# Kernel tuning notes

Hardware: AMD Instinct MI355X
Metric: run time of the kernel (lower is better)

## Reference

```python
"""Hybrid decoder trunk: two Hymba-style parallel-head-group layers.

Each layer: pre-RMSNorm -> ONE combined input projection whose columns are
partitioned between (A) a sliding-window grouped-query attention head group
(window 128, QK-norm, T5 relative-position bias shared across layers, learned
per-head attention sinks, banded 128-query blocks) and (B) a Mamba-2 SSD head
group (depthwise causal conv on x/B/C, grouped B/C, chunked scan, gated
RMSNorm with SiLU(z)). Head-group outputs are concatenated and mapped by ONE
output projection into the residual stream. Then pre-RMSNorm -> dense
squared-ReLU MLP (4 * D_MODEL) -> residual.

Inputs: x (BATCH, SEQ, D_MODEL) float32 plus per-layer parameters stacked on a
leading DEPTH axis and one shared relative-position bias table (32, 8).
Output: (BATCH, SEQ, D_MODEL).
"""
import math
import jax, jax.numpy as jnp
from jax import lax

D_MODEL = 1024
BATCH = 8
SEQ = 2048
DEPTH = 2

HEAD_DIM = 64
N_Q_HEADS = 8
N_KV_HEADS = 2
WINDOW = 128
BLOCK = 128
N_BUCKETS = 32
MAX_DISTANCE = 128
SSM_HEADS = 8
SSM_HEAD_DIM = 64
SSM_GROUPS = 2
SSM_STATE = 128
CONV_WIDTH = 4
CHUNK = 128
D_FF = 4 * D_MODEL

D_ATTN = N_Q_HEADS * HEAD_DIM
D_KV = N_KV_HEADS * HEAD_DIM
D_SSM = SSM_HEADS * SSM_HEAD_DIM
D_BC = SSM_GROUPS * SSM_STATE
D_CONV = D_SSM + 2 * D_BC
D_MIX = D_ATTN + D_SSM
D_IN = D_ATTN + 2 * D_KV + D_SSM + D_CONV + SSM_HEADS
SPLITS = [D_ATTN, D_ATTN + D_KV, D_ATTN + 2 * D_KV, D_ATTN + 2 * D_KV + D_SSM,
          D_ATTN + 2 * D_KV + D_SSM + D_CONV]
EPS = 1e-6


def rms_norm(x, g):
    xf = x.astype(jnp.float32)
    y = xf * lax.rsqrt(jnp.mean(jnp.square(xf), axis=-1, keepdims=True) + EPS)
    return (y * g.astype(jnp.float32)).astype(x.dtype)


def t5_causal_bucket(dist):
    max_exact = N_BUCKETS // 2
    d_f = jnp.maximum(dist, 1).astype(jnp.float32)
    large = max_exact + (jnp.log(d_f / max_exact) / math.log(MAX_DISTANCE / max_exact)
                         * (N_BUCKETS - max_exact)).astype(jnp.int32)
    large = jnp.minimum(large, N_BUCKETS - 1)
    return jnp.where(dist < max_exact, dist, large)


def band_bias_and_mask(rel_bias, n_blocks):
    qi = jnp.arange(BLOCK)[:, None]
    kj = jnp.arange(2 * BLOCK)[None, :]
    dist = qi + BLOCK - kj
    in_window = (dist >= 0) & (dist < WINDOW)
    bucket = t5_causal_bucket(jnp.clip(dist, 0, None))
    bias = jnp.transpose(rel_bias[bucket], (2, 0, 1))
    key_pos = jnp.arange(n_blocks)[:, None] * BLOCK + kj - BLOCK
    mask = in_window[None] & (key_pos >= 0)[:, None, :]
    return bias, mask


def sliding_window_attention(q, k, v, q_gain, k_gain, sinks, bias, mask):
    b, s = q.shape[:2]
    nb = s // BLOCK
    g = N_Q_HEADS // N_KV_HEADS
    q = rms_norm(q.reshape(b, s, N_Q_HEADS, HEAD_DIM), q_gain)
    k = rms_norm(k.reshape(b, s, N_KV_HEADS, HEAD_DIM), k_gain)
    v = v.reshape(b, s, N_KV_HEADS, HEAD_DIM)
    qb = q.reshape(b, nb, BLOCK, N_KV_HEADS, g, HEAD_DIM)

    def band(t):
        t = t.reshape(b, nb, BLOCK, N_KV_HEADS, HEAD_DIM)
        prev = jnp.pad(t, ((0, 0), (1, 0), (0, 0), (0, 0), (0, 0)))[:, :-1]
        return jnp.concatenate([prev, t], axis=2)

    kb, vb = band(k), band(v)
    scores = jnp.einsum('bnqhgd,bnkhd->bnhgqk', qb, kb).astype(jnp.float32) * (HEAD_DIM ** -0.5)
    scores = scores + bias.reshape(N_KV_HEADS, g, BLOCK, 2 * BLOCK).astype(jnp.float32)
    scores = jnp.where(mask[None, :, None, None], scores, -jnp.inf)
    sink = jnp.broadcast_to(sinks.reshape(N_KV_HEADS, g, 1, 1).astype(jnp.float32),
                            scores.shape[:-1] + (1,))
    probs = jax.nn.softmax(jnp.concatenate([scores, sink], axis=-1), axis=-1)[..., :-1]
    out = jnp.einsum('bnhgqk,bnkhd->bnqhgd', probs.astype(v.dtype), vb)
    return out.reshape(b, s, D_ATTN)


def causal_depthwise_conv(u, w, bias):
    out = lax.conv_general_dilated(u, w[:, None, :], window_strides=(1,),
                                   padding=[(CONV_WIDTH - 1, 0)],
                                   dimension_numbers=('NWC', 'WIO', 'NWC'),
                                   feature_group_count=u.shape[-1])
    return out + bias


def ssd_mixer(z, xbc, dt_raw, conv_w, conv_b, dt_bias, a_log, d_skip, norm_g):
    f32 = jnp.float32
    b, s = z.shape[:2]
    nc = s // CHUNK
    r = SSM_HEADS // SSM_GROUPS
    xbc = jax.nn.silu(causal_depthwise_conv(xbc, conv_w, conv_b))
    xs, bm, cm = jnp.split(xbc, [D_SSM, D_SSM + D_BC], axis=-1)
    xs = xs.astype(f32).reshape(b, nc, CHUNK, SSM_GROUPS, r, SSM_HEAD_DIM)
    bm = bm.astype(f32).reshape(b, nc, CHUNK, SSM_GROUPS, SSM_STATE)
    cm = cm.astype(f32).reshape(b, nc, CHUNK, SSM_GROUPS, SSM_STATE)
    dt = jax.nn.softplus(dt_raw.astype(f32) + dt_bias.astype(f32)).reshape(b, nc, CHUNK, SSM_GROUPS, r)
    a = -jnp.exp(a_log.astype(f32)).reshape(SSM_GROUPS, r)
    a_cs = jnp.cumsum(dt * a, axis=2)
    xdt = xs * dt[..., None]
    li = jnp.arange(CHUNK)
    causal = (li[:, None] >= li[None, :])[:, :, None, None]
    seg = a_cs[:, :, :, None] - a_cs[:, :, None, :]
    decay = jnp.exp(jnp.where(causal, seg, -jnp.inf))
    cb = jnp.einsum('bclgn,bcsgn->bclsg', cm, bm)
    y_diag = jnp.einsum('bclsgr,bcsgrp->bclgrp', cb[..., None] * decay, xdt)
    decay_to_end = jnp.exp(a_cs[:, :, -1:] - a_cs)
    states = jnp.einsum('bclgn,bclgr,bclgrp->bcgrpn', bm, decay_to_end, xdt)
    chunk_decay = jnp.exp(a_cs[:, :, -1])

    def step(h, inp):
        st, dec = inp
        return h * dec[..., None, None] + st, h

    h0 = jnp.zeros((b, SSM_GROUPS, r, SSM_HEAD_DIM, SSM_STATE), f32)
    _, prev = lax.scan(step, h0, (jnp.moveaxis(states, 1, 0), jnp.moveaxis(chunk_decay, 1, 0)))
    prev = jnp.moveaxis(prev, 0, 1)
    y_off = jnp.einsum('bclgn,bcgrpn,bclgr->bclgrp', cm, prev, jnp.exp(a_cs))
    y = y_diag + y_off + xs * d_skip.astype(f32).reshape(SSM_GROUPS, r)[:, :, None]
    y = y.reshape(b, s, D_SSM) * jax.nn.silu(z.astype(f32))
    yg = y.reshape(b, s, SSM_GROUPS, D_SSM // SSM_GROUPS)
    yg = yg * lax.rsqrt(jnp.mean(jnp.square(yg), axis=-1, keepdims=True) + EPS)
    y = yg.reshape(b, s, D_SSM) * norm_g.astype(f32)
    return y.astype(z.dtype)


def setup_inputs(seed: int = 0) -> dict:
    key = jax.random.key(seed)
    ks = jax.random.split(key, 20)
    nrm = jax.random.normal
    dt0 = jnp.exp(jax.random.uniform(ks[9], (DEPTH, SSM_HEADS), minval=math.log(1e-3), maxval=math.log(1e-1)))
    return {
        "x": nrm(ks[0], (BATCH, SEQ, D_MODEL), jnp.float32),
        "mix_norm_g": 1.0 + 0.01 * nrm(ks[1], (DEPTH, D_MODEL), jnp.float32),
        "w_in": nrm(ks[2], (DEPTH, D_MODEL, D_IN), jnp.float32) * D_MODEL ** -0.5,
        "q_gain": 1.0 + 0.01 * nrm(ks[3], (DEPTH, HEAD_DIM), jnp.float32),
        "k_gain": 1.0 + 0.01 * nrm(ks[4], (DEPTH, HEAD_DIM), jnp.float32),
        "sinks": 0.5 * nrm(ks[5], (DEPTH, N_Q_HEADS), jnp.float32),
        "rel_bias": 0.1 * nrm(ks[6], (N_BUCKETS, N_Q_HEADS), jnp.float32),
        "conv_w": nrm(ks[7], (DEPTH, CONV_WIDTH, D_CONV), jnp.float32) * CONV_WIDTH ** -0.5,
        "conv_b": 0.01 * nrm(ks[8], (DEPTH, D_CONV), jnp.float32),
        "dt_bias": dt0 + jnp.log(-jnp.expm1(-dt0)),
        "a_log": jnp.log(jax.random.uniform(ks[10], (DEPTH, SSM_HEADS), minval=1.0, maxval=16.0)),
        "d_skip": 1.0 + 0.01 * nrm(ks[11], (DEPTH, SSM_HEADS), jnp.float32),
        "ssm_norm_g": 1.0 + 0.01 * nrm(ks[12], (DEPTH, D_SSM), jnp.float32),
        "w_out": nrm(ks[13], (DEPTH, D_MIX, D_MODEL), jnp.float32) * D_MIX ** -0.5,
        "mlp_norm_g": 1.0 + 0.01 * nrm(ks[14], (DEPTH, D_MODEL), jnp.float32),
        "w_up": nrm(ks[15], (DEPTH, D_MODEL, D_FF), jnp.float32) * D_MODEL ** -0.5,
        "w_down": nrm(ks[16], (DEPTH, D_FF, D_MODEL), jnp.float32) * D_FF ** -0.5,
    }


def reference(x, mix_norm_g, w_in, q_gain, k_gain, sinks, rel_bias, conv_w, conv_b,
              dt_bias, a_log, d_skip, ssm_norm_g, w_out, mlp_norm_g, w_up, w_down):
    bias, mask = band_bias_and_mask(rel_bias, x.shape[1] // BLOCK)
    for l in range(DEPTH):
        h = rms_norm(x, mix_norm_g[l])
        proj = h @ w_in[l]
        q, k, v, z, xbc, dt_raw = jnp.split(proj, SPLITS, axis=-1)
        attn = sliding_window_attention(q, k, v, q_gain[l], k_gain[l], sinks[l], bias, mask)
        ssm = ssd_mixer(z, xbc, dt_raw, conv_w[l], conv_b[l], dt_bias[l], a_log[l],
                        d_skip[l], ssm_norm_g[l])
        x = x + jnp.concatenate([attn, ssm], axis=-1) @ w_out[l]
        h = rms_norm(x, mlp_norm_g[l])
        x = x + jnp.square(jax.nn.relu(h @ w_up[l])) @ w_down[l]
    return x
```

## Files before the change

kernel.hip:

```cpp
#include <hip/hip_runtime.h>
#include <cstdio>
#include <cstdint>
#define PROBE_REP 0


namespace pg8 {
#define PG8_LAS __attribute__((address_space(3)))
#define PG8_GAS __attribute__((address_space(1)))
typedef unsigned short bf16_t;
typedef short bf16x8 __attribute__((ext_vector_type(8)));
typedef float f32x4 __attribute__((ext_vector_type(4)));
typedef unsigned u32x4 __attribute__((ext_vector_type(4)));
constexpr int BM = 256, BK = 64, HALF = 128, HTB = HALF * BK * 2  , STAGE_BYTES = 8 * HTB, NXCD = 8, WGM = 8;

__host__ __device__ __forceinline__ int lds_byte(int r, int c) { const int st = (r >> 4) * 2 + (c >> 5), rr = r & 15, cc = c & 31, ob = rr * 64 + cc * 2; return st * 1024 + (ob ^ (((ob >> 9) & 1) << 5)); }
__host__ __device__ __forceinline__ void stage_rc(int b, int& R, int& C) { const int st = b / 1024, sb = b % 1024, swz = sb ^ (((sb >> 9) & 1) << 5); R = (st >> 1) * 16 + swz / 64; C = (st & 1) * 32 + (swz % 64) / 2; }
__host__ __device__ __forceinline__ int perm32(int rho) { const int n = rho >> 4, i = rho & 15; return 8 * (i >> 2) + 4 * n + (i & 3); }

struct Unit { int pm, pn; };
struct Gemm { const PG8_GAS bf16_t* A; const PG8_GAS bf16_t* Bt; int M, N, K, lda; };

struct StaticOrder {
    int nM, nN, nwg, G, c;
    __host__ __device__ void init(int M, int N, int G_, int c_) { nM = M / BM; nN = N / BM; nwg = nM * nN; G = G_; c = c_; }
// ... 434 lines not shown
    __syncthreads();
}
__device__ __forceinline__ void rstd_prepass(Frame& F, const pg8::GroupOrder& S, LAS float* tab) {
    const GAS float* SSQ = (const GAS float*)FWS(WS_SSQ) + (size_t)F.b * SEQ * 16;
    pg8::Unit u;
    for (int i = 0; i < 4 && S.next(i, u); ++i) {
        const int r = F.tid >> 1, h = F.tid & 1;
        const GAS f32x4* p = (const GAS f32x4*)(SSQ + (size_t)(u.pm * 256 + r) * 16 + h * 8);
        const f32x4 a = p[0], b = p[1];
        float s = (a.x + a.y) + (a.z + a.w) + (b.x + b.y) + (b.z + b.w);
        s += shx(s, 1, F.lane);
        if (h == 0) tab[i * 256 + r] = 1.0f / sqrtf(s * (1.0f / D) + EPS);
    }
    LDS_WAIT(); __syncthreads();
}
__device__ __forceinline__ int t5_bucket(int d) {
    if (d < 16) return d;
    return 16 + (d >= 19) + (d >= 21) + (d >= 24) + (d >= 27) + (d >= 31) + (d >= 35) + (d >= 40) + (d >= 46) + (d >= 52) + (d >= 59) + (d >= 67) + (d >= 77) + (d >= 87) + (d >= 99) + (d >= 113);
}
__device__ __forceinline__ void ld8(const GAS bf16* p, float (&v)[8]) {
    const v4u w = *(const GAS v4u*)p;
    v[0] = bflo(w.x); v[1] = bfhi(w.x); v[2] = bflo(w.y); v[3] = bfhi(w.y); v[4] = bflo(w.z); v[5] = bfhi(w.z); v[6] = bflo(w.w); v[7] = bfhi(w.w);
}
typedef short bf16x8_t __attribute__((ext_vector_type(8)));
typedef float f32x16 __attribute__((ext_vector_type(16)));
constexpr float LOG2E = 1.4426950408889634f;
__device__ __forceinline__ unsigned pkbf(float lo, float hi) { return pg8::cvt_pk_bf16(lo, hi); }
__device__ __forceinline__ int crow32(int i, int hh) { return (i & 3) + 8 * (i >> 2) + 4 * hh; }
__device__ __forceinline__ float silu_fast(float v) { return v * __builtin_amdgcn_rcpf(1.0f + __builtin_amdgcn_exp2f(-v * LOG2E)); }
__device__ __forceinline__ void unpk8(const v4u w, float (&v)[8]) {
    v[0] = bflo(w.x); v[1] = bfhi(w.x); v[2] = bflo(w.y); v[3] = bfhi(w.y); v[4] = bflo(w.z); v[5] = bfhi(w.z); v[6] = bflo(w.w); v[7] = bfhi(w.w);
}

constexpr int AT_KS = 0, AT_KSTRIDE = 144, AT_VT = 36864, AT_VSTRIDE = 520, AT_BIAS = AT_VT + 64 * AT_VSTRIDE, AT_BN = 192, AT_END = AT_BIAS + 4 * AT_BN * 4;
static_assert(AT_END <= RING_BYTES, "attention LDS");
__device__ __forceinline__ void attn_fast(Frame& F, int L, bool dummy = false) {
    GAS bf16* PROJ = (GAS bf16*)FB(BO_PROJ);
    const GAS float* qg = FIN(I_QG) + L * 64; const GAS float* kg = FIN(I_KG) + L * 64; const GAS float* sinks = FIN(I_SINK) + L * 8; const GAS float* rel_bias = FIN(I_RELB);
    LAS unsigned char* Ks = F.lds + AT_KS; LAS unsigned char* Vt = F.lds + AT_VT; LAS float* biasR = (LAS float*)(F.lds + AT_BIAS);
    const int tid = F.tid, lane = F.lane, wave = F.wave, q = lane & 31, hh = lane >> 5;
    const int unit = F.li, kvh = unit >> 4, qb = unit & 15, m0 = qb * 128;
    const int gi = wave >> 1, qh = wave & 1, hq = kvh * 4 + gi;
    v4u qraw[2][4];
#pragma unroll
    for (int s = 0; s < 2; ++s)
#pragma unroll
        for (int d0 = 0; d0 < 4; ++d0) qraw[s][d0] = *(const GAS v4u*)(PROJ + (size_t)(m0 + 64 * qh + 32 * s + q) * PP + CQ + hq * 64 + d0 * 16 + hh * 8);
    v4u kwv[4], vwv[4];
#pragma unroll
    for (int i = 0; i < 4; ++i) { const int c = tid + NTHREADS * i, key = c >> 3, part = c & 7; const bool valid = (qb > 0) || (key >= 128); const unsigned msk = valid ? 0xffffffffu : 0u;
        const GAS bf16* kp = PROJ + (size_t)(valid ? m0 + key - 128 : 0) * PP + CK + kvh * 64 + part * 8;
        v4u a_ = *(const GAS v4u*)kp, b_ = *(const GAS v4u*)(kp + (CV - CK));
        a_.x &= msk; a_.y &= msk; a_.z &= msk; a_.w &= msk; b_.x &= msk; b_.y &= msk; b_.z &= msk; b_.w &= msk; kwv[i] = a_; vwv[i] = b_; }
    const f32x4 kg0 = *(const GAS f32x4*)(kg + (tid & 7) * 8), kg1 = *(const GAS f32x4*)(kg + (tid & 7) * 8 + 4);
    f32x4 qgv[4][2];
#pragma unroll
    for (int d0 = 0; d0 < 4; ++d0) { qgv[d0][0] = *(const GAS f32x4*)(qg + d0 * 16 + hh * 8); qgv[d0][1] = *(const GAS f32x4*)(qg + d0 * 16 + hh * 8 + 4); }
    const float sinkv = sinks[hq];
    float bent[2];
#pragma unroll
    for (int k = 0; k < 2; ++k) { const int x = tid + NTHREADS * k, g_ = x / AT_BN, xx = x - g_ * AT_BN; const bool ok = (x < 4 * AT_BN) && (xx >= 32) && (xx < 160);
        const float v = rel_bias[t5_bucket(ok ? 159 - xx : 0) * 8 + kvh * 4 + (ok ? g_ : 0)]; bent[k] = ok ? v * LOG2E : 0.f; }
    __syncthreads();
    biasR[tid] = bent[0]; if (tid + NTHREADS < 4 * AT_BN) biasR[tid + NTHREADS] = bent[1];
#pragma unroll
    for (int i = 0; i < 4; ++i) {
        const int c = tid + NTHREADS * i, key = c >> 3, part = c & 7;
        const v4u kw = kwv[i], vw = vwv[i];
        float kv[8]; unpk8(kw, kv);
        float ss = 0.f;
#pragma unroll
        for (int e = 0; e < 8; ++e) ss += kv[e] * kv[e];
        ss += shx(ss, 1, lane); ss += shx(ss, 2, lane); ss += shx(ss, 4, lane);
        const float rk = __builtin_amdgcn_rsqf(ss * (1.0f / 64.0f) + EPS);
        const f32x4 g0 = kg0, g1 = kg1;
        v4u ko; ko.x = pkbf(kv[0] * rk * g0.x, kv[1] * rk * g0.y); ko.y = pkbf(kv[2] * rk * g0.z, kv[3] * rk * g0.w); ko.z = pkbf(kv[4] * rk * g1.x, kv[5] * rk * g1.y); ko.w = pkbf(kv[6] * rk * g1.z, kv[7] * rk * g1.w);
        *(LAS v4u*)(Ks + key * AT_KSTRIDE + part * 16) = ko;
        LAS unsigned short* vt = (LAS unsigned short*)(Vt + (part * 8) * AT_VSTRIDE + key * 2);
        vt[0 * (AT_VSTRIDE / 2)] = (unsigned short)(vw.x & 0xffffu); vt[1 * (AT_VSTRIDE / 2)] = (unsigned short)(vw.x >> 16);
        vt[2 * (AT_VSTRIDE / 2)] = (unsigned short)(vw.y & 0xffffu); vt[3 * (AT_VSTRIDE / 2)] = (unsigned short)(vw.y >> 16);
        vt[4 * (AT_VSTRIDE / 2)] = (unsigned short)(vw.z & 0xffffu); vt[5 * (AT_VSTRIDE / 2)] = (unsigned short)(vw.z >> 16);
        vt[6 * (AT_VSTRIDE / 2)] = (unsigned short)(vw.w & 0xffffu); vt[7 * (AT_VSTRIDE / 2)] = (unsigned short)(vw.w >> 16);
    }
    LDS_WAIT(); __syncthreads();
    const float sink2 = sinkv * LOG2E;
    const LAS float* bb = biasR + gi * AT_BN + 31 - q + 4 * hh;
    const int qm = q - 4 * hh;
#pragma unroll
    for (int s = 0; s < 2; ++s) {
        const int a = 64 * qh + 32 * s;
        GAS bf16* qrow = PROJ + (size_t)(m0 + a + q) * PP + CQ + hq * 64;
        float qv[4][8]; float ss = 0.f;
#pragma unroll
        for (int d0 = 0; d0 < 4; ++d0) { unpk8(qraw[s][d0], qv[d0]);
#pragma unroll
            for (int e = 0; e < 8; ++e) ss += qv[d0][e] * qv[d0][e]; }
        ss += shx(ss, 32, lane);
        const float rq = __builtin_amdgcn_rsqf(ss * (1.0f / 64.0f) + EPS) * (0.125f * LOG2E);
        bf16x8_t qf[4];
#pragma unroll
        for (int d0 = 0; d0 < 4; ++d0) { const f32x4 g0 = qgv[d0][0], g1 = qgv[d0][1];
            v4u w; w.x = pkbf(qv[d0][0] * rq * g0.x, qv[d0][1] * rq * g0.y); w.y = pkbf(qv[d0][2] * rq * g0.z, qv[d0][3] * rq * g0.w);
            w.z = pkbf(qv[d0][4] * rq * g1.x, qv[d0][5] * rq * g1.y); w.w = pkbf(qv[d0][6] * rq * g1.z, qv[d0][7] * rq * g1.w);
            qf[d0] = __builtin_bit_cast(bf16x8_t, w); }
        const int kt_lo = (qb == 0) ? 4 - (a >> 5) : 0;
        f32x16 S[5]; float mx = sink2;
#pragma unroll
        for (int kt = 0; kt < 5; ++kt) { f32x16 acc = {};
#pragma unroll
            for (int d0 = 0; d0 < 4; ++d0) { const bf16x8_t kf = *(const LAS bf16x8_t*)(Ks + (a + 32 * kt + q) * AT_KSTRIDE + d0 * 32 + hh * 16);
                acc = __builtin_amdgcn_mfma_f32_32x32x16_bf16(kf, qf[d0], acc, 0, 0, 0); }
            if (kt < kt_lo) {
#pragma unroll
                for (int i = 0; i < 16; ++i) acc[i] = -INFINITY;
            } else {
#pragma unroll
                for (int i = 0; i < 16; ++i) { const int t0 = (i & 3) + 8 * (i >> 2); float v = acc[i] + bb[32 * kt + t0];
                    if (kt == 0) v = fminf(v, (t0 > qm) ? INFINITY : -INFINITY);
                    if (kt == 4) v = fminf(v, (t0 <= qm) ? INFINITY : -INFINITY);
                    acc[i] = v; mx = fmaxf(mx, v); } }
            S[kt] = acc; }
        mx = fmaxf(mx, shx(mx, 32, lane));
        float lsum = 0.f; bf16x8_t pf[5][2];
#pragma unroll
        for (int kt = 0; kt < 5; ++kt) {
#pragma unroll
            for (int i = 0; i < 16; ++i) { const float p = __builtin_amdgcn_exp2f(S[kt][i] - mx); S[kt][i] = p; lsum += p; }
#pragma unroll
            for (int s2 = 0; s2 < 2; ++s2) { v4u w; w.x = pkbf(S[kt][8 * s2 + 0], S[kt][8 * s2 + 1]); w.y = pkbf(S[kt][8 * s2 + 2], S[kt][8 * s2 + 3]);
                w.z = pkbf(S[kt][8 * s2 + 4], S[kt][8 * s2 + 5]); w.w = pkbf(S[kt][8 * s2 + 6], S[kt][8 * s2 + 7]); pf[kt][s2] = __builtin_bit_cast(bf16x8_t, w); } }
        lsum += shx(lsum, 32, lane);
        lsum += __builtin_amdgcn_exp2f(sink2 - mx);
        f32x16 O[2] = {{}, {}};
#pragma unroll
        for (int kt = 0; kt < 5; ++kt)
#pragma unroll
            for (int s2 = 0; s2 < 2; ++s2)
#pragma unroll
                for (int db = 0; db < 2; ++db) { const LAS unsigned char* vb = Vt + (32 * db + q) * AT_VSTRIDE + (a + 32 * kt + 16 * s2 + 4 * hh) * 2;
                    const v2u lo = *(const LAS v2u*)vb, hi2 = *(const LAS v2u*)(vb + 16); v4u w; w.x = lo.x; w.y = lo.y; w.z = hi2.x; w.w = hi2.y;
                    O[db] = __builtin_amdgcn_mfma_f32_32x32x16_bf16(__builtin_bit_cast(bf16x8_t, w), pf[kt][s2], O[db], 0, 0, 0); }
        const float inv = __builtin_amdgcn_rcpf(lsum);
#pragma unroll
        for (int db = 0; db < 2; ++db)
#pragma unroll
            for (int g4 = 0; g4 < 4; ++g4) { v2u w; w.x = pkbf(O[db][4 * g4] * inv, O[db][4 * g4 + 1] * inv); w.y = pkbf(O[db][4 * g4 + 2] * inv, O[db][4 * g4 + 3] * inv);
                GAS bf16* orow = dummy ? (GAS bf16*)FB(BO_PREV) + (size_t)(m0 + a + q) * 512 + hq * 64 : qrow;
                *(GAS v2u*)(orow + 32 * db + 8 * g4 + 4 * hh) = w; }
    }
}

constexpr size_t WS_DTV = 3 * MiB + 512 * 1024;
constexpr int SD_ROW = 272, SD_XT = 264;
template <int NR> struct Raw8 { v4u u[NR + 3]; };
template <int NR> struct Raw4 { v2u u[NR + 3]; };
struct ConvW8 { f32x4 w[4][2], b[2]; };
struct ConvW4 { f32x4 w[4], b; };
template <int NR> __device__ __forceinline__ void conv_load(Raw8<NR>& R, const GAS bf16* PROJ, int m0, int c, int l0, int col0) {
#pragma unroll
    for (int i = 0; i < NR + 3; ++i) { const int row = l0 - 3 + i; const bool ok = (c > 0) || (row >= 0); const unsigned msk = ok ? 0xffffffffu : 0u;
        v4u x = *(const GAS v4u*)(PROJ + (size_t)(m0 + (ok ? row : 0)) * PP + col0); x.x &= msk; x.y &= msk; x.z &= msk; x.w &= msk; R.u[i] = x; }
}
template <int NR> __device__ __forceinline__ void conv_load(Raw4<NR>& R, const GAS bf16* PROJ, int m0, int c, int l0, int col0) {
#pragma unroll
    for (int i = 0; i < NR + 3; ++i) { const int row = l0 - 3 + i; const bool ok = (c > 0) || (row >= 0); const unsigned msk = ok ? 0xffffffffu : 0u;
        v2u x = *(const GAS v2u*)(PROJ + (size_t)(m0 + (ok ? row : 0)) * PP + col0); x.x &= msk; x.y &= msk; R.u[i] = x; }
}
__device__ __forceinline__ void convw_load(ConvW8& W, const GAS float* cw, const GAS float* cb) {
#pragma unroll
    for (int k = 0; k < 4; ++k) { W.w[k][0] = *(const GAS f32x4*)(cw + k * 1024); W.w[k][1] = *(const GAS f32x4*)(cw + k * 1024 + 4); }
    W.b[0] = *(const GAS f32x4*)cb; W.b[1] = *(const GAS f32x4*)(cb + 4);
}
__device__ __forceinline__ void convw_load(ConvW4& W, const GAS float* cw, const GAS float* cb) {
#pragma unroll
    for (int k = 0; k < 4; ++k) W.w[k] = *(const GAS f32x4*)(cw + k * 1024);
    W.b = *(const GAS f32x4*)cb;
}
template <int NR> __device__ __forceinline__ void conv_row(const Raw8<NR>& R, const ConvW8& W, int r, float (&out)[8]) {
    float acc[8];
#pragma unroll
    for (int e = 0; e < 8; ++e) acc[e] = W.b[e >> 2][e & 3];
#pragma unroll
    for (int k = 0; k < 4; ++k) { float u[8]; unpk8(R.u[r + k], u);
#pragma unroll
        for (int e = 0; e < 8; ++e) acc[e] += W.w[k][e >> 2][e & 3] * u[e]; }
#pragma unroll
    for (int e = 0; e < 8; ++e) out[e] = silu_fast(acc[e]);
}
template <int NR> __device__ __forceinline__ void conv_row(const Raw4<NR>& R, const ConvW4& W, int r, float (&out)[4]) {
    float acc[4];
#pragma unroll
    for (int e = 0; e < 4; ++e) acc[e] = W.b[e];
#pragma unroll
    for (int k = 0; k < 4; ++k) { const v2u x = R.u[r + k]; const float u[4] = {bflo(x.x), bfhi(x.x), bflo(x.y), bfhi(x.y)};
#pragma unroll
        for (int e = 0; e < 4; ++e) acc[e] += W.w[k][e] * u[e]; }
#pragma unroll
    for (int e = 0; e < 4; ++e) out[e] = silu_fast(acc[e]);
}
constexpr int S1_BMT = 0, S1_XW = 34816, S1_DT = S1_XW + 4 * 64 * SD_ROW, S1_ACS = S1_DT + 2048, S1_WT = S1_ACS + 2048, S1_END = S1_WT + 64;
static_assert(S1_END <= RING_BYTES, "SSD part 1 LDS");
__device__ __forceinline__ void ssd_states(Frame& F, int L) {
    const GAS bf16* PROJ = (const GAS bf16*)FB(BO_PROJ);
    const GAS float* conv_w = FIN(I_CONVW) + (size_t)L * 4 * 1024; const GAS float* conv_b = FIN(I_CONVB) + L * 1024;
    const GAS float* dt_bias = FIN(I_DTB) + L * 8; const GAS float* a_log = FIN(I_ALOG) + L * 8;
    const GAS float* DTRAW = (const GAS float*)FWS(WS_DTRAW) + (size_t)F.b * SEQ * 8; GAS float* ACS = (GAS float*)FWS(WS_ACS) + (size_t)F.b * SEQ * 8;
    GAS float* DTV = (GAS float*)FWS(WS_DTV) + (size_t)F.b * SEQ * 8; GAS float* CHDEC = (GAS float*)FWS(WS_CHDEC) + F.b * 128;
    GAS float* STATES = (GAS float*)FB(BO_STATES);
    LAS unsigned char* BmT = F.lds + S1_BMT; LAS unsigned char* XW = F.lds + S1_XW;
    LAS float* dt_l = (LAS float*)(F.lds + S1_DT); LAS float* acs_l = (LAS float*)(F.lds + S1_ACS); LAS float* wt = (LAS float*)(F.lds + S1_WT);
    const int wave = F.wave, unit = F.li, c = unit >> 1, g = unit & 1, m0 = c * 128;
    int tid = F.tid; asm volatile("" : "+v"(tid));
    int lane = tid & 63, q = lane & 31, hh = lane >> 5;
    const int xcg = tid & 31, xl0 = (tid >> 5) * 8, xcol = CX + g * 256 + xcg * 8;
    const int bcg = tid & 15, bl0 = (tid >> 4) * 4, bcol = CBM + g * 128 + bcg * 8;
    Raw8<8> xr; ConvW8 xw; Raw8<4> br; ConvW8 bw;
    conv_load(xr, PROJ, m0, c, xl0, xcol); convw_load(xw, conv_w + (xcol - CX), conv_b + (xcol - CX));
    conv_load(br, PROJ, m0, c, bl0, bcol); convw_load(bw, conv_w + (bcol - CX), conv_b + (bcol - CX));
    const int ar = tid >> 7, al = tid & 127, ahead = 4 * g + ar;
    const float dtraw = DTRAW[(size_t)(m0 + al) * 8 + ahead], dtb = dt_bias[ahead], alog = a_log[ahead];
    __syncthreads();
    { const float dtv = softplus_f(dtraw + dtb);
      float v = dtv * (-expf(alog));
#pragma unroll
      for (int o = 1; o < 64; o <<= 1) { const float t = shup(v, o, lane); if (lane >= o) v += t; }
      if (lane == 63) wt[wave] = v;
      LDS_WAIT(); __syncthreads();
      if (wave & 1) v += wt[wave - 1];
      dt_l[tid] = dtv; acs_l[tid] = v; ACS[(size_t)(m0 + al) * 8 + ahead] = v; DTV[(size_t)(m0 + al) * 8 + ahead] = dtv;
      if (al == 127) CHDEC[c * 8 + ahead] = expf(v); }
#pragma unroll
    for (int r = 0; r < 4; ++r) { float o[8]; conv_row(br, bw, r, o);
#pragma unroll
        for (int e = 0; e < 8; e += 2) { const unsigned w = pkbf(o[e], o[e + 1]);
            *(LAS unsigned short*)(BmT + (bcg * 8 + e) * SD_ROW + (bl0 + r) * 2) = (unsigned short)(w & 0xffffu); *(LAS unsigned short*)(BmT + (bcg * 8 + e + 1) * SD_ROW + (bl0 + r) * 2) = (unsigned short)(w >> 16); } }
    LDS_WAIT(); __syncthreads();
    { const int r4 = xcg >> 3, p0 = (xcg & 7) * 8; const float aend = acs_l[r4 * 128 + 127];
#pragma unroll
      for (int r = 0; r < 8; ++r) { float o[8]; conv_row(xr, xw, r, o); const int l = xl0 + r;
          const float sc = dt_l[r4 * 128 + l] * __builtin_amdgcn_exp2f((aend - acs_l[r4 * 128 + l]) * LOG2E);
#pragma unroll
          for (int e = 0; e < 8; e += 2) { const unsigned w = pkbf(o[e] * sc, o[e + 1] * sc);
              *(LAS unsigned short*)(XW + (r4 * 64 + p0 + e) * SD_ROW + l * 2) = (unsigned short)(w & 0xffffu); *(LAS unsigned short*)(XW + (r4 * 64 + p0 + e + 1) * SD_ROW + l * 2) = (unsigned short)(w >> 16); } } }
    LDS_WAIT(); __syncthreads();
    asm volatile("" : "+v"(tid)); lane = tid & 63; q = lane & 31; hh = lane >> 5;
    { const int r4 = wave >> 1, nt0 = (wave & 1) * 2, head = 4 * g + r4;
      f32x16 St[2][2] = {{{}, {}}, {{}, {}}};
#pragma unroll
      for (int ks = 0; ks < 8; ++ks) { bf16x8_t af[2], bfr[2];
#pragma unroll
          for (int pt = 0; pt < 2; ++pt) af[pt] = *(const LAS bf16x8_t*)(XW + (r4 * 64 + 32 * pt + q) * SD_ROW + (16 * ks + 8 * hh) * 2);
#pragma unroll
          for (int nn = 0; nn < 2; ++nn) bfr[nn] = *(const LAS bf16x8_t*)(BmT + (32 * (nt0 + nn) + q) * SD_ROW + (16 * ks + 8 * hh) * 2);
#pragma unroll
          for (int pt = 0; pt < 2; ++pt)
#pragma unroll
              for (int nn = 0; nn < 2; ++nn) St[pt][nn] = __builtin_amdgcn_mfma_f32_32x32x16_bf16(af[pt], bfr[nn], St[pt][nn], 0, 0, 0); }
      GAS float* sp = STATES + ((size_t)c * 8 + head) * 8192 + 32 * nt0 + q;
#pragma unroll
      for (int pt = 0; pt < 2; ++pt)
#pragma unroll
          for (int nn = 0; nn < 2; ++nn)
#pragma unroll
              for (int e = 0; e < 16; ++e) sp[(32 * pt + crow32(e, hh)) * 128 + 32 * nn] = St[pt][nn][e]; }
}
__device__ __forceinline__ void ssd_scan(Frame& F, int L) {
    const GAS float* STATES = (const GAS float*)FB(BO_STATES); const GAS float* CHDEC = (const GAS float*)FWS(WS_CHDEC) + F.b * 128; GAS bf16* PREV = (GAS bf16*)FB(BO_PREV);
    for (int idx = F.li * NTHREADS + F.tid; idx < 8 * 64 * 32; idx += GRP * NTHREADS) {
        const int n4 = idx & 31, p = (idx >> 5) & 63, head = idx >> 11;
        f32x4 s[16]; float dec[16];
#pragma unroll
        for (int c = 0; c < 16; ++c) { const size_t o = ((size_t)c * 8 + head) * 8192 + p * 128 + 4 * n4; s[c] = *(const GAS f32x4*)(STATES + o); dec[c] = CHDEC[c * 8 + head]; }
        f32x4 h = {0.f, 0.f, 0.f, 0.f};
#pragma unroll
        for (int c = 0; c < 16; ++c) { const size_t o = ((size_t)c * 8 + head) * 8192 + p * 128 + 4 * n4;
            v2u w; w.x = pkbf(h.x, h.y); w.y = pkbf(h.z, h.w); *(GAS v2u*)(PREV + o) = w;
            h = h * dec[c] + s[c]; }
    }
}
constexpr int S3_CM = 0, S3_BM = 34816, S3_HIMG = 64 * SD_XT + 64 * SD_ROW, S3_Z = 69632, S3_DT = S3_Z + 128 * SD_ROW, S3_ACS = S3_DT + 2048, S3_RSS = S3_ACS + 2048, S3_END = S3_RSS + 2048;
static_assert(2 * S3_HIMG <= S3_Z && S3_END <= RING_BYTES && 128 * 528 <= S3_DT, "SSD part 3 LDS");
__device__ __forceinline__ void ssd_out(Frame& F, int L, bool dummy = false) {
    GAS bf16* PROJ = (GAS bf16*)FB(BO_PROJ); const GAS bf16* PREV = (const GAS bf16*)FB(BO_PREV);
    const GAS float* conv_w = FIN(I_CONVW) + (size_t)L * 4 * 1024; const GAS float* conv_b = FIN(I_CONVB) + L * 1024;
    const GAS float* d_skip = FIN(I_DSKIP) + L * 8; const GAS float* ssm_g = FIN(I_SSMG) + L * 512;
    const GAS float* ACS = (const GAS float*)FWS(WS_ACS) + (size_t)F.b * SEQ * 8; const GAS float* DTV = (const GAS float*)FWS(WS_DTV) + (size_t)F.b * SEQ * 8;
    LAS unsigned char* Cm = F.lds + S3_CM; LAS unsigned char* Bm = F.lds + S3_BM; LAS unsigned char* Zt = F.lds + S3_Z;
    LAS float* dt_l = (LAS float*)(F.lds + S3_DT); LAS float* acs_l = (LAS float*)(F.lds + S3_ACS); LAS float* rss = (LAS float*)(F.lds + S3_RSS);
    const int wave = F.wave, unit = F.li, c = unit >> 1, g = unit & 1, m0 = c * 128;
    int tid = F.tid; asm volatile("" : "+v"(tid));
    int lane = tid & 63, q = lane & 31, hh = lane >> 5;
    const int bcg = tid & 31, bl0 = (tid >> 5) * 8, isC = bcg >> 4, bn0 = (bcg & 15) * 8, bcol = (isC ? CCM : CBM) + g * 128 + bn0;
    Raw8<8> br; ConvW8 bw;
    conv_load(br, PROJ, m0, c, bl0, bcol); convw_load(bw, conv_w + (bcol - CX), conv_b + (bcol - CX));
    const float dt_in = DTV[(size_t)(m0 + (tid & 127)) * 8 + 4 * g + (tid >> 7)], acs_in = ACS[(size_t)(m0 + (tid & 127)) * 8 + 4 * g + (tid >> 7)];
    __syncthreads();
    dt_l[tid] = dt_in; acs_l[tid] = acs_in * LOG2E;
#pragma unroll
    for (int r = 0; r < 8; ++r) { float o[8]; conv_row(br, bw, r, o);
        v4u pk; pk.x = pkbf(o[0], o[1]); pk.y = pkbf(o[2], o[3]); pk.z = pkbf(o[4], o[5]); pk.w = pkbf(o[6], o[7]);
        *(LAS v4u*)((isC ? Cm : Bm) + (bl0 + r) * SD_ROW + bn0 * 2) = pk; }
    v4u pw[4], zw[4]; Raw4<8> xr; ConvW4 xw;
    const int xcg = tid & 31, xl0 = (tid >> 5) * 8, xh = xcg >> 4, xp0 = (xcg & 15) * 4;
#define S3_D1_LOAD_PZ(hp_) do { \
        _Pragma("unroll") for (int k = 0; k < 4; ++k) { const int ch = tid + NTHREADS * k; \
            { const int hd = ch >> 10, rem = ch & 1023, p = rem >> 4, n8 = rem & 15; pw[k] = *(const GAS v4u*)(PREV + ((size_t)c * 8 + 4 * g + 2 * (hp_) + hd) * 8192 + p * 128 + n8 * 8); } \
            { const int l = ch >> 4, c8 = ch & 15; zw[k] = *(const GAS v4u*)(PROJ + (size_t)(m0 + l) * PP + CZ + (4 * g + 2 * (hp_)) * 64 + c8 * 8); } } } while (0)
#define S3_D1_LOAD_X(hp_) do { \
        const int col0 = CX + (4 * g + 2 * (hp_) + xh) * 64 + xp0; conv_load(xr, PROJ, m0, c, xl0, col0); convw_load(xw, conv_w + (col0 - CX), conv_b + (col0 - CX)); } while (0)
    S3_D1_LOAD_PZ(0); S3_D1_LOAD_X(0);
    LDS_WAIT(); __syncthreads();
    asm volatile("" : "+v"(tid)); lane = tid & 63; q = lane & 31; hh = lane >> 5;
    const int j = (wave < 4) ? (wave & 3) : 3 - (wave & 3), h2 = wave >> 2;
    f32x16 cbT[4]; bf16x8_t cf[8];
#pragma unroll
    for (int ks = 0; ks < 8; ++ks) cf[ks] = *(const LAS bf16x8_t*)(Cm + (32 * j + q) * SD_ROW + (16 * ks + 8 * hh) * 2);
#pragma unroll
    for (int i = 0; i < 4; ++i) { f32x16 acc = {};
        if (i <= j) {
#pragma unroll
            for (int ks = 0; ks < 8; ++ks) { const bf16x8_t bfr = *(const LAS bf16x8_t*)(Bm + (32 * i + q) * SD_ROW + (16 * ks + 8 * hh) * 2);
                acc = __builtin_amdgcn_mfma_f32_32x32x16_bf16(bfr, cf[ks], acc, 0, 0, 0); } }
        cbT[i] = acc; }
    unsigned vk[2][16];
#pragma unroll
    for (int hp = 0; hp < 2; ++hp) {
        if (hp == 1) S3_D1_LOAD_X(1);
        __syncthreads();
        {
          const int r = 2 * hp + xh;
          LAS unsigned char* T1 = F.lds + xh * S3_HIMG;
#pragma unroll
          for (int rr = 0; rr < 8; ++rr) { float o[4]; conv_row(xr, xw, rr, o); const int l = xl0 + rr; const float dtv = dt_l[r * 128 + l];
#pragma unroll
              for (int e = 0; e < 4; e += 2) { const unsigned w = pkbf(o[e] * dtv, o[e + 1] * dtv);
                  *(LAS unsigned short*)(T1 + (xp0 + e) * SD_XT + l * 2) = (unsigned short)(w & 0xffffu); *(LAS unsigned short*)(T1 + (xp0 + e + 1) * SD_XT + l * 2) = (unsigned short)(w >> 16); } }
#pragma unroll
          for (int k = 0; k < 4; ++k) { const int ch = tid + NTHREADS * k;
              { const int hd = ch >> 10, rem = ch & 1023, p = rem >> 4, n8 = rem & 15; *(LAS v4u*)(F.lds + hd * S3_HIMG + 64 * SD_XT + p * SD_ROW + n8 * 16) = pw[k]; }
              { const int l = ch >> 4, c8 = ch & 15; *(LAS v4u*)(Zt + l * SD_ROW + c8 * 16) = zw[k]; } } }
        LDS_WAIT(); __syncthreads();
        asm volatile("" : "+v"(tid)); lane = tid & 63; q = lane & 31; hh = lane >> 5;
        const int r = 2 * hp + h2, head = 4 * g + r;
        const LAS unsigned char* T1 = F.lds + h2 * S3_HIMG; const LAS unsigned char* P1 = T1 + 64 * SD_XT;
        f32x16 O[2] = {{}, {}};
#pragma unroll
        for (int ks = 0; ks < 8; ++ks)
#pragma unroll
            for (int pt = 0; pt < 2; ++pt) { const bf16x8_t af = *(const LAS bf16x8_t*)(P1 + (32 * pt + q) * SD_ROW + (16 * ks + 8 * hh) * 2);
                O[pt] = __builtin_amdgcn_mfma_f32_32x32x16_bf16(af, cf[ks], O[pt], 0, 0, 0); }
        const float acl = acs_l[r * 128 + 32 * j + q], diag = d_skip[head] * __builtin_amdgcn_rcpf(dt_l[r * 128 + 32 * j + q]);
        { const float ea = __builtin_amdgcn_exp2f(acl);
#pragma unroll
          for (int pt = 0; pt < 2; ++pt)
#pragma unroll
              for (int e = 0; e < 16; ++e) O[pt][e] *= ea; }
        const int qm = q - 4 * hh;
#pragma unroll
        for (int i = 0; i < 4; ++i) { if (i <= j) {
            float xv[16];
            const LAS float* ap = acs_l + r * 128 + 32 * i + 4 * hh;
            float av[16];
#pragma unroll
            for (int e = 0; e < 16; ++e) av[e] = ap[(e & 3) + 8 * (e >> 2)];
            if (i < j) {
#pragma unroll
                for (int e = 0; e < 16; ++e) xv[e] = cbT[i][e] * __builtin_amdgcn_exp2f(acl - av[e]);
            } else {
#pragma unroll
                for (int e = 0; e < 16; ++e) { const int t0 = (e & 3) + 8 * (e >> 2);
                    const float m01 = (t0 <= qm) ? 1.0f : 0.0f, dg = (t0 == qm) ? diag : 0.0f;
                    xv[e] = cbT[i][e] * __builtin_amdgcn_exp2f(fminf(acl - av[e], 0.f)) * m01 + dg; } }
#pragma unroll
            for (int s2 = 0; s2 < 2; ++s2) { v4u w; w.x = pkbf(xv[8 * s2 + 0], xv[8 * s2 + 1]); w.y = pkbf(xv[8 * s2 + 2], xv[8 * s2 + 3]); w.z = pkbf(xv[8 * s2 + 4], xv[8 * s2 + 5]); w.w = pkbf(xv[8 * s2 + 6], xv[8 * s2 + 7]);
                const bf16x8_t xf = __builtin_bit_cast(bf16x8_t, w);
#pragma unroll
                for (int pt = 0; pt < 2; ++pt) { const LAS unsigned char* ab = T1 + (32 * pt + q) * SD_XT + (32 * i + 16 * s2 + 4 * hh) * 2;
                    const v2u lo = *(const LAS v2u*)ab, hi2 = *(const LAS v2u*)(ab + 16); v4u aw; aw.x = lo.x; aw.y = lo.y; aw.z = hi2.x; aw.w = hi2.y;
                    O[pt] = __builtin_amdgcn_mfma_f32_32x32x16_bf16(__builtin_bit_cast(bf16x8_t, aw), xf, O[pt], 0, 0, 0); } } } }
        if (hp == 0) S3_D1_LOAD_PZ(1);
        float ss = 0.f;
#pragma unroll
        for (int pt = 0; pt < 2; ++pt)
#pragma unroll
            for (int g4 = 0; g4 < 4; ++g4) { const int p = 32 * pt + 8 * g4 + 4 * hh;
                const v2u zz = *(const LAS v2u*)(Zt + (32 * j + q) * SD_ROW + (64 * h2 + p) * 2);
                const float u0 = O[pt][4 * g4] * silu_fast(bflo(zz.x)), u1 = O[pt][4 * g4 + 1] * silu_fast(bfhi(zz.x)), u2 = O[pt][4 * g4 + 2] * silu_fast(bflo(zz.y)), u3 = O[pt][4 * g4 + 3] * silu_fast(bfhi(zz.y));
                ss += (u0 * u0 + u1 * u1) + (u2 * u2 + u3 * u3);
                vk[hp][pt * 8 + g4 * 2] = pkbf(u0, u1); vk[hp][pt * 8 + g4 * 2 + 1] = pkbf(u2, u3); }
        ss += shx(ss, 32, lane);
        if (hh == 0) rss[r * 128 + 32 * j + q] = ss;
    }
#undef S3_D1_LOAD_PZ
#undef S3_D1_LOAD_X
    LDS_WAIT(); __syncthreads();
    asm volatile("" : "+v"(tid)); lane = tid & 63; q = lane & 31; hh = lane >> 5;
    { const int l = 32 * j + q; const float tot = (rss[l] + rss[128 + l]) + (rss[256 + l] + rss[384 + l]);
      const float rn = __builtin_amdgcn_rsqf(tot * (1.0f / 256.0f) + EPS);
      LAS unsigned char* Ot = F.lds;
#pragma unroll
      for (int hp = 0; hp < 2; ++hp) { const int r = 2 * hp + h2, head = 4 * g + r;
#pragma unroll
          for (int pt = 0; pt < 2; ++pt)
#pragma unroll
              for (int g4 = 0; g4 < 4; ++g4) { const int p = 32 * pt + 8 * g4 + 4 * hh;
                  const f32x4 ng = *(const GAS f32x4*)(ssm_g + head * 64 + p);
                  const unsigned w0 = vk[hp][pt * 8 + g4 * 2], w1 = vk[hp][pt * 8 + g4 * 2 + 1];
                  v2u w; w.x = pkbf(bflo(w0) * rn * ng.x, bfhi(w0) * rn * ng.y); w.y = pkbf(bflo(w1) * rn * ng.z, bfhi(w1) * rn * ng.w);
                  *(LAS v2u*)(Ot + l * 528 + (r * 64 + p) * 2) = w; } } }
    LDS_WAIT(); __syncthreads();
    asm volatile("" : "+v"(tid));
#pragma unroll
    for (int k = 0; k < 8; ++k) { const int ch = tid + NTHREADS * k, l = ch >> 5, c8 = ch & 31;
        const v4u w = *(const LAS v4u*)(F.lds + l * 528 + c8 * 16);
        GAS bf16* orow = dummy ? (GAS bf16*)FB(BO_STATES) + (size_t)(m0 + l) * 512 : PROJ + (size_t)(m0 + l) * PP + CZ;
        *(GAS v4u*)(orow + g * 256 + c8 * 8) = w; }
}

__device__ __forceinline__ void ph_inproj(Frame& F, int L) {
    LAS float* rstd_tab = (LAS float*)(F.lds + RSTD_OFF);
    int li_ = F.li; asm volatile("" : "+s"(li_)); pg8::GroupOrder S; S.init(NPROJ, li_);
    const GAS f32x4* sp = (const GAS f32x4*)((const GAS float*)FWS(WS_SSQ) + ((size_t)F.b * SEQ + (li_ & 7) * 256 + (F.tid >> 1)) * 16 + (F.tid & 1) * 8);
    pg8::Gemm g{(const GAS bf16*)FWS(WS_XB) + (size_t)F.b * SEQ * D, (const GAS bf16*)FWS(WS_WIN) + (size_t)L * NPROJ * D, SEQ, NPROJ, D, D};
    pg8::EpiProj E{(GAS bf16*)FB(BO_PROJ), (GAS float*)FWS(WS_DTRAW) + (size_t)F.b * SEQ * 8, rstd_tab, sp[0], sp[1]};
    pg8::gemm_phase<pg8::EpiProj, pg8::GroupOrder, true, true>(F.lds + RING_OFF, g, S, E);
}
__device__ __forceinline__ void ph_outproj(Frame& F, int L, bool dummy = false) {
    int li_ = F.li; asm volatile("" : "+s"(li_)); pg8::GroupOrder S; S.init(D, li_);
    pg8::Gemm g{(const GAS bf16*)FB(BO_PROJ), (const GAS bf16*)FWS(WS_WOUT) + (size_t)L * D * D, SEQ, D, D, PP};
    GAS bf16* XBb = (GAS bf16*)FWS(WS_XB) + (size_t)F.b * SEQ * D;
    pg8::EpiRes<false> E{XBb, (GAS float*)FWS(WS_SSQ) + (size_t)F.b * SEQ * 16, nullptr, dummy ? (GAS bf16*)FB(BO_YPART) : XBb};
    pg8::gemm_phase<pg8::EpiRes<false>, pg8::GroupOrder, false, true>(F.lds + RING_OFF, g, S, E);
}
__device__ __forceinline__ void ph_up(Frame& F, int L) {
    LAS float* rstd_tab = (LAS float*)(F.lds + RSTD_OFF);
    int li_ = F.li; asm volatile("" : "+s"(li_)); pg8::GroupOrder S; S.init(FF, li_);
    const GAS f32x4* sp = (const GAS f32x4*)((const GAS float*)FWS(WS_SSQ) + ((size_t)F.b * SEQ + (li_ & 7) * 256 + (F.tid >> 1)) * 16 + (F.tid & 1) * 8);
    pg8::Gemm g{(const GAS bf16*)FWS(WS_XB) + (size_t)F.b * SEQ * D, (const GAS bf16*)FWS(WS_WUP) + (size_t)L * FF * D, SEQ, FF, D, D};
    pg8::EpiUp E{(GAS bf16*)FB(BO_HID), FF, rstd_tab, sp[0], sp[1]};
// ... 79 lines not shown
```

Before: 871.5 us.

## Use ds_read_tr16 transpose loads instead of scattered 16-bit LDS transposed stores

The attention V tile, the SSD state B/X tiles and the SSD output X tile are now stored row-major in LDS with wide vector stores. The needed transposed MFMA operand fragments are read back with the gfx950 ds_read_tr16_b64 transpose-read instruction. This replaces many scattered 16-bit LDS stores and split 64-bit reads, and changes several LDS layouts and strides. It also caches the SSM norm gain in LDS instead of reloading it from global memory.

```diff
diff --git a/kernel.hip b/kernel.hip
--- a/kernel.hip
+++ b/kernel.hip
@@ -490,7 +490,14 @@
     v[0] = bflo(w.x); v[1] = bfhi(w.x); v[2] = bflo(w.y); v[3] = bfhi(w.y); v[4] = bflo(w.z); v[5] = bfhi(w.z); v[6] = bflo(w.w); v[7] = bfhi(w.w);
 }
 
-constexpr int AT_KS = 0, AT_KSTRIDE = 144, AT_VT = 36864, AT_VSTRIDE = 520, AT_BIAS = AT_VT + 64 * AT_VSTRIDE, AT_BN = 192, AT_END = AT_BIAS + 4 * AT_BN * 4;
+typedef short v4i16_t __attribute__((ext_vector_type(4)));
+template <int RH, int RSEC> __device__ __forceinline__ bf16x8_t tr_frag(const LAS unsigned char* img, int stride, int rbase, int cbase, int lane) {
+    const LAS unsigned char* p = img + (rbase + RH * (lane >> 5) + ((lane & 15) >> 2)) * stride + (cbase + 16 * ((lane >> 4) & 1) + 4 * (lane & 3)) * 2;
+    const v4i16_t a = __builtin_amdgcn_ds_read_tr16_b64_v4i16((LAS v4i16_t*)p), b = __builtin_amdgcn_ds_read_tr16_b64_v4i16((LAS v4i16_t*)(p + RSEC * stride));
+    return (bf16x8_t){a[0], a[1], a[2], a[3], b[0], b[1], b[2], b[3]};
+}
+constexpr int AT_KS = 0, AT_KSTRIDE = 144, AT_VT = 36864, AT_VSTRIDE = 192, AT_BIAS = AT_VT + 256 * AT_VSTRIDE;
+constexpr int AT_BN = 192, AT_END = AT_BIAS + 4 * AT_BN * 4;
 static_assert(AT_END <= RING_BYTES, "attention LDS");
 __device__ __forceinline__ void attn_fast(Frame& F, int L, bool dummy = false) {
     GAS bf16* PROJ = (GAS bf16*)FB(BO_PROJ);
@@ -534,11 +541,7 @@
         const f32x4 g0 = kg0, g1 = kg1;
         v4u ko; ko.x = pkbf(kv[0] * rk * g0.x, kv[1] * rk * g0.y); ko.y = pkbf(kv[2] * rk * g0.z, kv[3] * rk * g0.w); ko.z = pkbf(kv[4] * rk * g1.x, kv[5] * rk * g1.y); ko.w = pkbf(kv[6] * rk * g1.z, kv[7] * rk * g1.w);
         *(LAS v4u*)(Ks + key * AT_KSTRIDE + part * 16) = ko;
-        LAS unsigned short* vt = (LAS unsigned short*)(Vt + (part * 8) * AT_VSTRIDE + key * 2);
-        vt[0 * (AT_VSTRIDE / 2)] = (unsigned short)(vw.x & 0xffffu); vt[1 * (AT_VSTRIDE / 2)] = (unsigned short)(vw.x >> 16);
-        vt[2 * (AT_VSTRIDE / 2)] = (unsigned short)(vw.y & 0xffffu); vt[3 * (AT_VSTRIDE / 2)] = (unsigned short)(vw.y >> 16);
-        vt[4 * (AT_VSTRIDE / 2)] = (unsigned short)(vw.z & 0xffffu); vt[5 * (AT_VSTRIDE / 2)] = (unsigned short)(vw.z >> 16);
-        vt[6 * (AT_VSTRIDE / 2)] = (unsigned short)(vw.w & 0xffffu); vt[7 * (AT_VSTRIDE / 2)] = (unsigned short)(vw.w >> 16);
+        *(LAS v4u*)(Vt + key * AT_VSTRIDE + part * 16) = vw;
     }
     LDS_WAIT(); __syncthreads();
     const float sink2 = sinkv * LOG2E;
@@ -595,9 +598,8 @@
 #pragma unroll
             for (int s2 = 0; s2 < 2; ++s2)
 #pragma unroll
-                for (int db = 0; db < 2; ++db) { const LAS unsigned char* vb = Vt + (32 * db + q) * AT_VSTRIDE + (a + 32 * kt + 16 * s2 + 4 * hh) * 2;
-                    const v2u lo = *(const LAS v2u*)vb, hi2 = *(const LAS v2u*)(vb + 16); v4u w; w.x = lo.x; w.y = lo.y; w.z = hi2.x; w.w = hi2.y;
-                    O[db] = __builtin_amdgcn_mfma_f32_32x32x16_bf16(__builtin_bit_cast(bf16x8_t, w), pf[kt][s2], O[db], 0, 0, 0); }
+                for (int db = 0; db < 2; ++db)
+                    O[db] = __builtin_amdgcn_mfma_f32_32x32x16_bf16(tr_frag<4, 8>(Vt, AT_VSTRIDE, a + 32 * kt + 16 * s2, 32 * db, lane), pf[kt][s2], O[db], 0, 0, 0);
         const float inv = __builtin_amdgcn_rcpf(lsum);
 #pragma unroll
         for (int db = 0; db < 2; ++db)
@@ -656,7 +658,7 @@
 #pragma unroll
     for (int e = 0; e < 4; ++e) out[e] = silu_fast(acc[e]);
 }
-constexpr int S1_BMT = 0, S1_XW = 34816, S1_DT = S1_XW + 4 * 64 * SD_ROW, S1_ACS = S1_DT + 2048, S1_WT = S1_ACS + 2048, S1_END = S1_WT + 64;
+constexpr int S1_BSTR = 320, S1_XSTR = 576, S1_BMT = 0, S1_XW = 128 * S1_BSTR, S1_DT = S1_XW + 128 * S1_XSTR, S1_ACS = S1_DT + 2048, S1_WT = S1_ACS + 2048, S1_END = S1_WT + 64;
 static_assert(S1_END <= RING_BYTES, "SSD part 1 LDS");
 __device__ __forceinline__ void ssd_states(Frame& F, int L) {
     const GAS bf16* PROJ = (const GAS bf16*)FB(BO_PROJ);
@@ -689,17 +691,15 @@
       if (al == 127) CHDEC[c * 8 + ahead] = expf(v); }
 #pragma unroll
     for (int r = 0; r < 4; ++r) { float o[8]; conv_row(br, bw, r, o);
-#pragma unroll
-        for (int e = 0; e < 8; e += 2) { const unsigned w = pkbf(o[e], o[e + 1]);
-            *(LAS unsigned short*)(BmT + (bcg * 8 + e) * SD_ROW + (bl0 + r) * 2) = (unsigned short)(w & 0xffffu); *(LAS unsigned short*)(BmT + (bcg * 8 + e + 1) * SD_ROW + (bl0 + r) * 2) = (unsigned short)(w >> 16); } }
+        v4u pk; pk.x = pkbf(o[0], o[1]); pk.y = pkbf(o[2], o[3]); pk.z = pkbf(o[4], o[5]); pk.w = pkbf(o[6], o[7]);
+        *(LAS v4u*)(BmT + (bl0 + r) * S1_BSTR + bcg * 16) = pk; }
     LDS_WAIT(); __syncthreads();
-    { const int r4 = xcg >> 3, p0 = (xcg & 7) * 8; const float aend = acs_l[r4 * 128 + 127];
+    { const int r4 = xcg >> 3; const float aend = acs_l[r4 * 128 + 127];
 #pragma unroll
       for (int r = 0; r < 8; ++r) { float o[8]; conv_row(xr, xw, r, o); const int l = xl0 + r;
           const float sc = dt_l[r4 * 128 + l] * __builtin_amdgcn_exp2f((aend - acs_l[r4 * 128 + l]) * LOG2E);
-#pragma unroll
-          for (int e = 0; e < 8; e += 2) { const unsigned w = pkbf(o[e] * sc, o[e + 1] * sc);
-              *(LAS unsigned short*)(XW + (r4 * 64 + p0 + e) * SD_ROW + l * 2) = (unsigned short)(w & 0xffffu); *(LAS unsigned short*)(XW + (r4 * 64 + p0 + e + 1) * SD_ROW + l * 2) = (unsigned short)(w >> 16); } } }
+          v4u pk; pk.x = pkbf(o[0] * sc, o[1] * sc); pk.y = pkbf(o[2] * sc, o[3] * sc); pk.z = pkbf(o[4] * sc, o[5] * sc); pk.w = pkbf(o[6] * sc, o[7] * sc);
+          *(LAS v4u*)(XW + l * S1_XSTR + xcg * 16) = pk; } }
     LDS_WAIT(); __syncthreads();
     asm volatile("" : "+v"(tid)); lane = tid & 63; q = lane & 31; hh = lane >> 5;
     { const int r4 = wave >> 1, nt0 = (wave & 1) * 2, head = 4 * g + r4;
@@ -707,9 +707,9 @@
 #pragma unroll
       for (int ks = 0; ks < 8; ++ks) { bf16x8_t af[2], bfr[2];
 #pragma unroll
-          for (int pt = 0; pt < 2; ++pt) af[pt] = *(const LAS bf16x8_t*)(XW + (r4 * 64 + 32 * pt + q) * SD_ROW + (16 * ks + 8 * hh) * 2);
-#pragma unroll
-          for (int nn = 0; nn < 2; ++nn) bfr[nn] = *(const LAS bf16x8_t*)(BmT + (32 * (nt0 + nn) + q) * SD_ROW + (16 * ks + 8 * hh) * 2);
+          for (int pt = 0; pt < 2; ++pt) af[pt] = tr_frag<8, 4>(XW, S1_XSTR, 16 * ks, r4 * 64 + 32 * pt, lane);
+#pragma unroll
+          for (int nn = 0; nn < 2; ++nn) bfr[nn] = tr_frag<8, 4>(BmT, S1_BSTR, 16 * ks, 32 * (nt0 + nn), lane);
 #pragma unroll
           for (int pt = 0; pt < 2; ++pt)
 #pragma unroll
@@ -736,8 +736,9 @@
             h = h * dec[c] + s[c]; }
     }
 }
-constexpr int S3_CM = 0, S3_BM = 34816, S3_HIMG = 64 * SD_XT + 64 * SD_ROW, S3_Z = 69632, S3_DT = S3_Z + 128 * SD_ROW, S3_ACS = S3_DT + 2048, S3_RSS = S3_ACS + 2048, S3_END = S3_RSS + 2048;
-static_assert(2 * S3_HIMG <= S3_Z && S3_END <= RING_BYTES && 128 * 528 <= S3_DT, "SSD part 3 LDS");
+constexpr int S3_XSTR = 320, S3_CM = 0, S3_BM = 34816, S3_XD = 0, S3_PV = 128 * S3_XSTR, S3_PVH = 64 * SD_ROW, S3_Z = S3_PV + 2 * S3_PVH;
+constexpr int S3_DT = S3_Z + 128 * SD_ROW, S3_ACS = S3_DT + 2048, S3_RSS = S3_ACS + 2048, S3_NG = S3_RSS + 2048, S3_END = S3_NG + 1024;
+static_assert(S3_BM + 34816 <= S3_DT && S3_END <= RING_BYTES && 128 * 528 <= S3_DT, "SSD part 3 LDS");
 __device__ __forceinline__ void ssd_out(Frame& F, int L, bool dummy = false) {
     GAS bf16* PROJ = (GAS bf16*)FB(BO_PROJ); const GAS bf16* PREV = (const GAS bf16*)FB(BO_PREV);
     const GAS float* conv_w = FIN(I_CONVW) + (size_t)L * 4 * 1024; const GAS float* conv_b = FIN(I_CONVB) + L * 1024;
@@ -752,8 +753,11 @@
     Raw8<8> br; ConvW8 bw;
     conv_load(br, PROJ, m0, c, bl0, bcol); convw_load(bw, conv_w + (bcol - CX), conv_b + (bcol - CX));
     const float dt_in = DTV[(size_t)(m0 + (tid & 127)) * 8 + 4 * g + (tid >> 7)], acs_in = ACS[(size_t)(m0 + (tid & 127)) * 8 + 4 * g + (tid >> 7)];
+    const float ng_in = ssm_g[g * 256 + (tid & 255)];
+    LAS float* ng_l = (LAS float*)(F.lds + S3_NG);
     __syncthreads();
     dt_l[tid] = dt_in; acs_l[tid] = acs_in * LOG2E;
+    if (tid < 256) ng_l[tid] = ng_in;
 #pragma unroll
     for (int r = 0; r < 8; ++r) { float o[8]; conv_row(br, bw, r, o);
         v4u pk; pk.x = pkbf(o[0], o[1]); pk.y = pkbf(o[2], o[3]); pk.z = pkbf(o[4], o[5]); pk.w = pkbf(o[6], o[7]);
@@ -787,20 +791,18 @@
         __syncthreads();
         {
           const int r = 2 * hp + xh;
-          LAS unsigned char* T1 = F.lds + xh * S3_HIMG;
 #pragma unroll
           for (int rr = 0; rr < 8; ++rr) { float o[4]; conv_row(xr, xw, rr, o); const int l = xl0 + rr; const float dtv = dt_l[r * 128 + l];
-#pragma unroll
-              for (int e = 0; e < 4; e += 2) { const unsigned w = pkbf(o[e] * dtv, o[e + 1] * dtv);
-                  *(LAS unsigned short*)(T1 + (xp0 + e) * SD_XT + l * 2) = (unsigned short)(w & 0xffffu); *(LAS unsigned short*)(T1 + (xp0 + e + 1) * SD_XT + l * 2) = (unsigned short)(w >> 16); } }
+              v2u pk; pk.x = pkbf(o[0] * dtv, o[1] * dtv); pk.y = pkbf(o[2] * dtv, o[3] * dtv);
+              *(LAS v2u*)(F.lds + S3_XD + l * S3_XSTR + (xh * 64 + xp0) * 2) = pk; }
 #pragma unroll
           for (int k = 0; k < 4; ++k) { const int ch = tid + NTHREADS * k;
-              { const int hd = ch >> 10, rem = ch & 1023, p = rem >> 4, n8 = rem & 15; *(LAS v4u*)(F.lds + hd * S3_HIMG + 64 * SD_XT + p * SD_ROW + n8 * 16) = pw[k]; }
+              { const int hd = ch >> 10, rem = ch & 1023, p = rem >> 4, n8 = rem & 15; *(LAS v4u*)(F.lds + S3_PV + hd * S3_PVH + p * SD_ROW + n8 * 16) = pw[k]; }
               { const int l = ch >> 4, c8 = ch & 15; *(LAS v4u*)(Zt + l * SD_ROW + c8 * 16) = zw[k]; } } }
         LDS_WAIT(); __syncthreads();
         asm volatile("" : "+v"(tid)); lane = tid & 63; q = lane & 31; hh = lane >> 5;
         const int r = 2 * hp + h2, head = 4 * g + r;
-        const LAS unsigned char* T1 = F.lds + h2 * S3_HIMG; const LAS unsigned char* P1 = T1 + 64 * SD_XT;
+        const LAS unsigned char* XD = F.lds + S3_XD; const LAS unsigned char* P1 = F.lds + S3_PV + h2 * S3_PVH;
         f32x16 O[2] = {{}, {}};
 #pragma unroll
         for (int ks = 0; ks < 8; ++ks)
@@ -833,9 +835,8 @@
             for (int s2 = 0; s2 < 2; ++s2) { v4u w; w.x = pkbf(xv[8 * s2 + 0], xv[8 * s2 + 1]); w.y = pkbf(xv[8 * s2 + 2], xv[8 * s2 + 3]); w.z = pkbf(xv[8 * s2 + 4], xv[8 * s2 + 5]); w.w = pkbf(xv[8 * s2 + 6], xv[8 * s2 + 7]);
                 const bf16x8_t xf = __builtin_bit_cast(bf16x8_t, w);
 #pragma unroll
-                for (int pt = 0; pt < 2; ++pt) { const LAS unsigned char* ab = T1 + (32 * pt + q) * SD_XT + (32 * i + 16 * s2 + 4 * hh) * 2;
-                    const v2u lo = *(const LAS v2u*)ab, hi2 = *(const LAS v2u*)(ab + 16); v4u aw; aw.x = lo.x; aw.y = lo.y; aw.z = hi2.x; aw.w = hi2.y;
-                    O[pt] = __builtin_amdgcn_mfma_f32_32x32x16_bf16(__builtin_bit_cast(bf16x8_t, aw), xf, O[pt], 0, 0, 0); } } } }
+                for (int pt = 0; pt < 2; ++pt)
+                    O[pt] = __builtin_amdgcn_mfma_f32_32x32x16_bf16(tr_frag<4, 8>(XD, S3_XSTR, 32 * i + 16 * s2, 64 * h2 + 32 * pt, lane), xf, O[pt], 0, 0, 0); } } }
         if (hp == 0) S3_D1_LOAD_PZ(1);
         float ss = 0.f;
 #pragma unroll
@@ -862,7 +863,7 @@
           for (int pt = 0; pt < 2; ++pt)
 #pragma unroll
               for (int g4 = 0; g4 < 4; ++g4) { const int p = 32 * pt + 8 * g4 + 4 * hh;
-                  const f32x4 ng = *(const GAS f32x4*)(ssm_g + head * 64 + p);
+                  const f32x4 ng = *(const LAS f32x4*)(ng_l + r * 64 + p);
                   const unsigned w0 = vk[hp][pt * 8 + g4 * 2], w1 = vk[hp][pt * 8 + g4 * 2 + 1];
                   v2u w; w.x = pkbf(bflo(w0) * rn * ng.x, bfhi(w0) * rn * ng.y); w.y = pkbf(bflo(w1) * rn * ng.z, bfhi(w1) * rn * ng.w);
                   *(LAS v2u*)(Ot + l * 528 + (r * 64 + p) * 2) = w; } } }
```

After: 866.3 us. About the same (-0.6%).
